# Kernel tuning notes

Measured on AMD Instinct MI355X. Metric: run time of the kernel, lower is better.

Reference implementation:

```python
"""Two-layer conditioned hybrid decoder trunk.

Layer 0 (even): adaLN-modulated RMSNorm, then ONE combined input projection
whose columns are split between a short gated convolution mixer (A, 8 channel
groups of 64) and an HGRN2 gated linear recurrence with state expansion
(B, 4 heads, 128x128 state per head, chunkwise form). The two outputs are
concatenated and sent through ONE output projection, followed by a gated
residual add and an adaLN-modulated squared-ReLU MLP.
Layer 1 (odd): adaLN-modulated RMSNorm, gMLP-style chunked spatial gating
(C, 4 head groups, 128x128 causal position-mixing matrix per group), gated
residual add, squared-ReLU MLP. A final RMSNorm closes the trunk.

Inputs: x (BATCH, SEQ, D_MODEL) float32, c (BATCH, D_MODEL) float32, params.
Output: (BATCH, SEQ, D_MODEL).
"""
import jax, jax.numpy as jnp
from jax import lax
import numpy as np

D_MODEL = 1024
BATCH = 8
SEQ = 4096
DEPTH = 2

N_EVEN = (DEPTH + 1) // 2
N_ODD = DEPTH // 2
EPS = 1e-6
A_WIDTH = D_MODEL // 2
CONV_WIDTH = 3
B_WIDTH = D_MODEL // 2
HG_HEADS = 4
HG_DK = B_WIDTH // HG_HEADS
HG_DV = B_WIDTH // HG_HEADS
HG_CHUNK = 64
IN0_SIZES = (A_WIDTH, A_WIDTH, A_WIDTH, B_WIDTH, B_WIDTH, B_WIDTH, B_WIDTH)
IN0_COLS = sum(IN0_SIZES)
IN0_SPLITS = tuple(int(s) for s in np.cumsum(IN0_SIZES)[:-1])
GM_WIDTH = D_MODEL
GM_GROUPS = 4
GM_CHUNK = 128
D_FF = 4 * D_MODEL


def rmsnorm(x, g):
    xf = x.astype(jnp.float32)
    inv = lax.rsqrt(jnp.mean(xf * xf, axis=-1, keepdims=True) + EPS)
    return (xf * inv).astype(x.dtype) * g


def layernorm(x, g, b):
    xf = x.astype(jnp.float32)
    mu = jnp.mean(xf, axis=-1, keepdims=True)
    xc = xf - mu
    inv = lax.rsqrt(jnp.mean(xc * xc, axis=-1, keepdims=True) + EPS)
    return (xc * inv).astype(x.dtype) * g + b


def ada_modulation(c, w, b):
    m = jnp.einsum('bd,de->be', jax.nn.silu(c), w) + b
    return jnp.split(m[:, None, :], 6, axis=-1)


def short_conv_mixer(gate_b, gate_c, h, w_conv, b_conv):
    z = gate_c * h
    s = z.shape[1]
    zp = jnp.pad(z, ((0, 0), (CONV_WIDTH - 1, 0), (0, 0)))
    conv = b_conv
    for tap in range(CONV_WIDTH):
        conv = conv + zp[:, tap:tap + s, :] * w_conv[tap]
    return gate_b * conv


def hgrn2_mixer(q, f_logit, i, g, lower_bound, gain):
    f32 = jnp.float32
    bsz, s, _ = q.shape
    n_chunks = s // HG_CHUNK
    lb = lower_bound.astype(f32)
    f = lb + (1.0 - lb) * jax.nn.sigmoid(f_logit.astype(f32))
    log_f = jnp.log(f)
    k = 1.0 - f

    def to_chunks(t, d):
        return t.reshape(bsz, n_chunks, HG_CHUNK, HG_HEADS, d).transpose(1, 0, 3, 2, 4)

    qc = to_chunks(q.astype(f32), HG_DK)
    kc = to_chunks(k, HG_DK)
    lfc = to_chunks(log_f, HG_DK)
    vc = to_chunks(i.astype(f32), HG_DV)
    causal = jnp.tril(jnp.ones((HG_CHUNK, HG_CHUNK), dtype=bool))[:, :, None]

    def step(state, inp):
        qb, kb, lfb, vb = inp
        cum = jnp.cumsum(lfb, axis=2)
        o_inter = jnp.einsum('bhck,bhkv->bhcv', qb * jnp.exp(cum), state)
        diff = cum[:, :, :, None, :] - cum[:, :, None, :, :]
        decay = jnp.exp(jnp.where(causal, diff, -jnp.inf))
        scores = jnp.einsum('bhtk,bhtsk,bhsk->bhts', qb, decay, kb)
        o_intra = jnp.einsum('bhts,bhsv->bhtv', scores, vb)
        last = cum[:, :, -1:, :]
        k_dec = kb * jnp.exp(last - cum)
        new_state = (jnp.exp(last[:, :, 0, :])[..., None] * state
                     + jnp.einsum('bhck,bhcv->bhkv', k_dec, vb))
        return new_state, o_inter + o_intra

    s0 = jnp.zeros((bsz, HG_HEADS, HG_DK, HG_DV), f32)
    _, o = lax.scan(step, s0, (qc, kc, lfc, vc))
    o = o.transpose(1, 0, 3, 2, 4).reshape(bsz, s, HG_HEADS, HG_DV)
    o = o * lax.rsqrt(jnp.mean(o * o, axis=-1, keepdims=True) + EPS)
    o = o.reshape(bsz, s, HG_HEADS * HG_DV) * gain.astype(f32) * jax.nn.silu(g.astype(f32))
    return o.astype(q.dtype)


def spatial_gating_mixer(z, ln_g, ln_b, w_s, b_s):
    u, v = jnp.split(z, 2, axis=-1)
    v = layernorm(v, ln_g, ln_b)
    bsz, s, e = v.shape
    vc = v.reshape(bsz, s // GM_CHUNK, GM_CHUNK, GM_GROUPS, e // GM_GROUPS)
    mask = jnp.tril(jnp.ones((GM_CHUNK, GM_CHUNK), dtype=w_s.dtype))
    w = w_s * mask
    mixed = jnp.einsum('gts,bnsgd->bntgd', w, vc) + b_s.T[None, None, :, :, None]
    return u * mixed.reshape(bsz, s, e)


def setup_inputs(seed: int = 0) -> dict:
    key = jax.random.key(seed)
    ks = jax.random.split(key, 24)
    nrm = jax.random.normal
    D = D_MODEL
    inp = {}
    inp["x"] = nrm(ks[0], (BATCH, SEQ, D), jnp.float32)
    inp["c"] = nrm(ks[1], (BATCH, D), jnp.float32)
    inp["ada_w"] = nrm(ks[2], (DEPTH, D, 6 * D), jnp.float32) * D ** -0.5
    inp["ada_b"] = nrm(ks[3], (DEPTH, 6 * D), jnp.float32) * 0.02
    inp["norm_mix_g"] = 1.0 + 0.02 * nrm(ks[4], (DEPTH, D), jnp.float32)
    inp["norm_ffn_g"] = 1.0 + 0.02 * nrm(ks[5], (DEPTH, D), jnp.float32)
    inp["w_in0"] = nrm(ks[6], (N_EVEN, D, IN0_COLS), jnp.float32) * D ** -0.5
    inp["conv_w"] = nrm(ks[7], (N_EVEN, CONV_WIDTH, A_WIDTH), jnp.float32) * CONV_WIDTH ** -0.5
    inp["conv_b"] = 0.02 * nrm(ks[8], (N_EVEN, A_WIDTH), jnp.float32)
    inp["hg_lb"] = 0.5 * nrm(ks[9], (DEPTH + 1, B_WIDTH), jnp.float32)
    inp["hg_gain"] = 1.0 + 0.02 * nrm(ks[10], (N_EVEN, B_WIDTH), jnp.float32)
    inp["w_out0"] = nrm(ks[11], (N_EVEN, A_WIDTH + B_WIDTH, D), jnp.float32) * (A_WIDTH + B_WIDTH) ** -0.5
    inp["w_in1"] = nrm(ks[12], (N_ODD, D, 2 * GM_WIDTH), jnp.float32) * D ** -0.5
    inp["b_in1"] = 0.02 * nrm(ks[13], (N_ODD, 2 * GM_WIDTH), jnp.float32)
    inp["gm_ln_g"] = 1.0 + 0.02 * nrm(ks[14], (N_ODD, GM_WIDTH), jnp.float32)
    inp["gm_ln_b"] = 0.02 * nrm(ks[15], (N_ODD, GM_WIDTH), jnp.float32)
    inp["gm_ws"] = nrm(ks[16], (N_ODD, GM_GROUPS, GM_CHUNK, GM_CHUNK), jnp.float32) * GM_CHUNK ** -0.5
    inp["gm_bs"] = 1.0 + 0.02 * nrm(ks[17], (N_ODD, GM_GROUPS, GM_CHUNK), jnp.float32)
    inp["w_out1"] = nrm(ks[18], (N_ODD, GM_WIDTH, D), jnp.float32) * GM_WIDTH ** -0.5
    inp["w_ff1"] = nrm(ks[19], (DEPTH, D, D_FF), jnp.float32) * D ** -0.5
    inp["w_ff2"] = nrm(ks[20], (DEPTH, D_FF, D), jnp.float32) * D_FF ** -0.5
    inp["final_g"] = 1.0 + 0.02 * nrm(ks[21], (D,), jnp.float32)
    return inp


def reference(x, c, ada_w, ada_b, norm_mix_g, norm_ffn_g, w_in0, conv_w, conv_b,
              hg_lb, hg_gain, w_out0, w_in1, b_in1, gm_ln_g, gm_ln_b, gm_ws, gm_bs,
              w_out1, w_ff1, w_ff2, final_g):
    lower_bounds = jnp.cumsum(jax.nn.softmax(hg_lb.astype(jnp.float32), axis=0), axis=0)
    for layer in range(DEPTH):
        sh1, sc1, g1, sh2, sc2, g2 = ada_modulation(c, ada_w[layer], ada_b[layer])
        h = rmsnorm(x, norm_mix_g[layer]) * (1.0 + sc1) + sh1
        j = layer // 2
        if layer % 2 == 0:
            p = jnp.einsum('bsd,de->bse', h, w_in0[j])
            a_b, a_c, a_h, b_q, b_f, b_i, b_g = jnp.split(p, IN0_SPLITS, axis=-1)
            y_a = short_conv_mixer(a_b, a_c, a_h, conv_w[j], conv_b[j])
            y_b = hgrn2_mixer(b_q, b_f, b_i, b_g, lower_bounds[layer], hg_gain[j])
            y = jnp.einsum('bse,ed->bsd', jnp.concatenate([y_a, y_b], axis=-1), w_out0[j])
        else:
            z = jax.nn.gelu(jnp.einsum('bsd,de->bse', h, w_in1[j]) + b_in1[j])
            y = spatial_gating_mixer(z, gm_ln_g[j], gm_ln_b[j], gm_ws[j], gm_bs[j])
            y = jnp.einsum('bse,ed->bsd', y, w_out1[j])
        x = x + g1 * y
        h = rmsnorm(x, norm_ffn_g[layer]) * (1.0 + sc2) + sh2
        hid = jnp.square(jax.nn.relu(jnp.einsum('bsd,df->bsf', h, w_ff1[layer])))
        x = x + g2 * jnp.einsum('bsf,fd->bsd', hid, w_ff2[layer])
    return rmsnorm(x, final_g)
```

## Files before the change

### kernel.hip

```cpp
#include <hip/hip_runtime.h>
#include <hip/hip_cooperative_groups.h>
#include <cstdio>
#include <cstdint>
namespace cg = cooperative_groups;
namespace pg8 {
#define PG8_LAS __attribute__((address_space(3)))
typedef unsigned short bf16_t;
typedef short bf16x8 __attribute__((ext_vector_type(8)));
typedef float f32x4 __attribute__((ext_vector_type(4)));
typedef unsigned u32x4 __attribute__((ext_vector_type(4)));
constexpr int BM = 256, BK = 64, HALF = 128, HTB = HALF * BK * 2  , STAGE_BYTES = 8 * HTB, NXCD = 8, WGM = 8;

__host__ __device__ __forceinline__ int lds_byte(int r, int c) { const int st = (r >> 4) * 2 + (c >> 5), rr = r & 15, cc = c & 31, ob = rr * 64 + cc * 2; return st * 1024 + (ob ^ (((ob >> 9) & 1) << 5)); }
__host__ __device__ __forceinline__ void stage_rc(int b, int& R, int& C) { const int st = b / 1024, sb = b % 1024, swz = sb ^ (((sb >> 9) & 1) << 5); R = (st >> 1) * 16 + swz / 64; C = (st & 1) * 32 + (swz % 64) / 2; }
__host__ __device__ __forceinline__ int perm32(int rho) { const int n = rho >> 4, i = rho & 15; return 8 * (i >> 2) + 4 * n + (i & 3); }

struct Unit { int pm, pn; };
struct Gemm { const bf16_t* A; const bf16_t* Bt; int M, N, K; };

struct StaticOrder {
    int nM, nN, nwg, G, c;
    __host__ __device__ void init(int M, int N, int G_, int c_) { nM = M / BM; nN = N / BM; nwg = nM * nN; G = G_; c = c_; }
    __host__ __device__ bool next(int i, Unit& u) const {
        const long L = (long)i * G + c; if (L >= nwg) return false;
// ... 19 lines not shown
        const int row0 = u.pm * BM + wr * 64 + fr; const int col0 = u.pn * BM + wc * 32 + 8 * fq;
        f32x4 bv[2][2];
#pragma unroll
        for (int bj = 0; bj < 2; ++bj)
#pragma unroll
            for (int n = 0; n < 2; ++n) bv[bj][n] = bias ? *(const f32x4*)(bias + col0 + bj * HALF + 4 * n) : (f32x4){0.f, 0.f, 0.f, 0.f};
#pragma unroll
        for (int ai = 0; ai < 2; ++ai)
#pragma unroll
            for (int m = 0; m < 4; ++m) { bf16_t* rowp = O + (size_t)(row0 + ai * HALF + m * 16) * ldc + col0;
#pragma unroll
                for (int bj = 0; bj < 2; ++bj) { f32x4 v0 = acc[ai][bj][m][0] + bv[bj][0], v1 = acc[ai][bj][m][1] + bv[bj][1];
                    if (ACT == 1) {
#pragma unroll
                        for (int i = 0; i < 4; ++i) { v0[i] = gelu_tanh(v0[i]); v1[i] = gelu_tanh(v1[i]); } }
                    if (ACT == 2) {
#pragma unroll
                        for (int i = 0; i < 4; ++i) { const float a = fmaxf(v0[i], 0.f), b = fmaxf(v1[i], 0.f); v0[i] = a * a; v1[i] = b * b; } }
                    u32x4 w; w.x = cvt_pk_bf16(v0[0], v0[1]); w.y = cvt_pk_bf16(v0[2], v0[3]); w.z = cvt_pk_bf16(v1[0], v1[1]); w.w = cvt_pk_bf16(v1[2], v1[3]);
                    *(u32x4*)(rowp + bj * HALF) = w; } }
    }
};
struct EpiResGate {
    static constexpr bool PERM = false, AFTER_DRAIN = false;
    const float* base; float* out; const float* gate;
    __device__ __forceinline__ void operator()(const f32x4 (&acc)[2][2][4][2], const Unit& u, int wr, int wc, int fr, int fq) const {
        const int row0 = u.pm * BM + wr * 64 + fr; const int col0 = u.pn * BM + wc * 32 + 4 * fq; const int b = u.pm >> 4;
        f32x4 gv[2][2];
#pragma unroll
        for (int bj = 0; bj < 2; ++bj)
#pragma unroll
            for (int n = 0; n < 2; ++n) gv[bj][n] = *(const f32x4*)(gate + (size_t)b * 6144 + col0 + bj * HALF + n * 16);
#pragma unroll
        for (int ai = 0; ai < 2; ++ai)
#pragma unroll
            for (int m = 0; m < 4; ++m) { const size_t off = (size_t)(row0 + ai * HALF + m * 16) * 1024 + col0;
#pragma unroll
                for (int bj = 0; bj < 2; ++bj)
#pragma unroll
                    for (int n = 0; n < 2; ++n) { const f32x4 bs = *(const f32x4*)(base + off + bj * HALF + n * 16);
                        *(f32x4*)(out + off + bj * HALF + n * 16) = bs + gv[bj][n] * acc[ai][bj][m][n]; }
                asm volatile("" ::: "memory"); }
    }
};
template <class Epi, class Sched, bool ALIGN_EPI = false, bool SP2 = false>
__device__ __forceinline__ void gemm_phase(PG8_LAS unsigned char* lds, const Gemm g, const Sched& S, const Epi& E) {
    const int tid = threadIdx.x, wid = __builtin_amdgcn_readfirstlane(tid >> 6), lane = tid & 63, wr = wid >> 2, wc = wid & 3, fr = lane & 15, fq = lane >> 4;
    const int K = g.K, nt = K / BK;
    unsigned voffA[2], voffB[2];
#pragma unroll
    for (int i = 0; i < 2; ++i) { int R, C; stage_rc(tid * 16 + i * 8192, R, C); const int Rb = Epi::PERM ? ((R & ~31) + perm32(R & 31)) : R;
        voffA[i] = (unsigned)(R * K + C) * 2u; voffB[i] = (unsigned)(Rb * K + C) * 2u; }
    const size_t kstep = (size_t)(BK * 2);
    const size_t hstep = (size_t)HALF * K * 2;
    const size_t tstep = 2 * hstep;
    const unsigned ldsw = (unsigned)wid * 1024u;
    const int aoff = lds_byte(wr * 64 + fr, fq * 8), boff = lds_byte(wc * 32 + fr, fq * 8);
#define PG8_SA(b, h) (((b) * 2 + (h)) * HTB)
#define PG8_SB(b, h) ((4 + (b) * 2 + (h)) * HTB)
#define PG8_STAGE(bufoff, gbase, voff) do { _Pragma("unroll") for (int _i = 0; _i < 2; ++_i) \
        __builtin_amdgcn_global_load_lds((const unsigned*)((const char*)(gbase) + (voff)[_i]), (PG8_LAS unsigned*)(lds + (bufoff) + ldsw + _i * 8192), 16, 0, 0); } while (0)
#define PG8_LDA(dst, b, h) do { _Pragma("unroll") for (int m = 0; m < 4; ++m) _Pragma("unroll") for (int k = 0; k < 2; ++k) dst[m][k] = *(const PG8_LAS bf16x8*)(lds + PG8_SA(b, h) + aoff + m * 2048 + k * 1024); } while (0)
#define PG8_LDB(dst, b, h) do { _Pragma("unroll") for (int n = 0; n < 2; ++n) _Pragma("unroll") for (int k = 0; k < 2; ++k) dst[n][k] = *(const PG8_LAS bf16x8*)(lds + PG8_SB(b, h) + boff + n * 2048 + k * 1024); } while (0)
#define PG8_MMA(ai, bj, At, Bt) do { __builtin_amdgcn_s_setprio(1); _Pragma("unroll") for (int m = 0; m < 4; ++m) _Pragma("unroll") for (int n = 0; n < 2; ++n) _Pragma("unroll") for (int k = 0; k < 2; ++k) \
        acc[ai][bj][m][n] = __builtin_amdgcn_mfma_f32_16x16x32_bf16(Bt[n][k], At[m][k], acc[ai][bj][m][n], 0, 0, 0); __builtin_amdgcn_s_setprio(0); } while (0)
#define PG8_WAIT_V(n) asm volatile("s_waitcnt vmcnt(" #n ")" ::: "memory")
#define PG8_WAIT_L(n) asm volatile("s_waitcnt lgkmcnt(" #n ")" ::: "memory")
#define PG8_BAR __builtin_amdgcn_s_barrier()
#define PG8_SCHED __builtin_amdgcn_sched_barrier(0)
    Unit cur, nxt; int ui = 0;
    if (!S.next(0, cur)) return;
    f32x4 acc[2][2][4][2];
#pragma unroll
    for (int a = 0; a < 2; ++a)
#pragma unroll
// ... 68 lines not shown
                    for (int n = 0; n < 2; ++n) acc[a][b][m][n] = (f32x4){0.f, 0.f, 0.f, 0.f};
        cur = nxt; cA = nA; cB = nB; ++ui;
        if constexpr (ALIGN_EPI) { if (wr == 1) PG8_BAR; }
    }
    PG8_WAIT_V(0);
    if constexpr (!ALIGN_EPI) { if (wr == 0) PG8_BAR; }
    PG8_BAR;
    if constexpr (Epi::AFTER_DRAIN) { E.fused(acc, cur, wr, wc, fr, fq, lds, wid, lane); S.done(cur); }
#undef PG8_SA
#undef PG8_SB
#undef PG8_STAGE
#undef PG8_LDA
#undef PG8_LDB
#undef PG8_MMA
#undef PG8_WAIT_V
#undef PG8_WAIT_L
#undef PG8_BAR
#undef PG8_SCHED
}
}
namespace mk {
#define LAS __attribute__((address_space(3)))
typedef unsigned short bf16;
typedef short bf16x8 __attribute__((ext_vector_type(8)));
typedef short s16x4 __attribute__((ext_vector_type(4)));
typedef float f32x4 __attribute__((ext_vector_type(4)));
typedef unsigned v4u __attribute__((ext_vector_type(4)));
typedef unsigned v2u __attribute__((ext_vector_type(2)));

constexpr int BATCH = 8, SEQ = 4096, D = 1024, M = BATCH * SEQ, FF = 4096, NIN0 = 3584, NIN1 = 2048;
constexpr int NT = 512;
constexpr float EPS = 1e-6f;
constexpr size_t MiB = 1u << 20;
constexpr size_t WS_MODP = 0;
constexpr size_t WS_MODF = 3 * MiB;
constexpr size_t WS_DEC = 4 * MiB;
constexpr size_t WS_BAR = 5 * MiB, BAR_ZERO_BYTES = 16384;
constexpr int MISC_OFF = 131072;
constexpr size_t WS_WIN0 = 8 * MiB, WS_WOUT0 = 15 * MiB, WS_WIN1 = 17 * MiB, WS_WOUT1 = 21 * MiB, WS_WFF1 = 23 * MiB, WS_WFF2 = 39 * MiB;
constexpr size_t WS_H = 56 * MiB;
constexpr size_t WS_P = 120 * MiB;
constexpr size_t WS_S = 376 * MiB;
constexpr size_t WS_END = 440 * MiB;
constexpr int LDS_BYTES = 147456;
constexpr int NPH = 18;

struct Args { const float* in[22]; float* out; unsigned char* ws; int ph_lo, ph_hi; };

__device__ __forceinline__ float bf2f(unsigned u) { return __builtin_bit_cast(float, u << 16); }
__device__ __forceinline__ float bflo(unsigned w) { return __builtin_bit_cast(float, w << 16); }
__device__ __forceinline__ float bfhi(unsigned w) { return __builtin_bit_cast(float, w & 0xffff0000u); }
__device__ __forceinline__ unsigned pk2(float lo, float hi) { return pg8::cvt_pk_bf16(lo, hi); }
__device__ __forceinline__ unsigned short f2bf(float f) { return (unsigned short)(pg8::cvt_pk_bf16(f, 0.f) & 0xffffu); }
__device__ __forceinline__ float wave_sum(float v) {
#pragma unroll
    for (int o = 1; o < 64; o <<= 1) v += __shfl_xor(v, o);
    return v;
}
__device__ __forceinline__ float sigmoidf_(float x) { return __builtin_amdgcn_rcpf(1.0f + __expf(-x)); }
__device__ __forceinline__ float siluf_(float x) { return x * sigmoidf_(x); }

__device__ __forceinline__ bf16x8 rowfrag(LAS const unsigned char* T, int pitchB, int r0, int k0, int fr, int fq) {
    return *(LAS const bf16x8*)(T + (r0 + fr) * pitchB + (k0 + 8 * fq) * 2);
}
typedef short v4i16_t __attribute__((ext_vector_type(4)));
__device__ __forceinline__ bf16x8 trfrag(LAS const unsigned char* T, int pitchB, int k0, int n0, int lane) {
    const int g = lane >> 4, q = (lane & 15) >> 2, pp = lane & 3;
    LAS const unsigned char* p0 = T + (k0 + 8 * g + q) * pitchB + (n0 + 4 * pp) * 2;
    const v4i16_t a = __builtin_amdgcn_ds_read_tr16_b64_v4i16((LAS v4i16_t*)p0);
    const v4i16_t b = __builtin_amdgcn_ds_read_tr16_b64_v4i16((LAS v4i16_t*)(p0 + 4 * pitchB));
    return (bf16x8){a.x, a.y, a.z, a.w, b.x, b.y, b.z, b.w};
}
#define MFMA16(a, b, c) __builtin_amdgcn_mfma_f32_16x16x32_bf16((a), (b), (c), 0, 0, 0)

#define XB_TMO      128
#define XB_XCNT(j)  (256  + 64 * (j))
// ... 35 lines not shown
}

__device__ __forceinline__ void xcd_barrier(const XcdBarrier& b) {
    asm volatile("s_waitcnt vmcnt(0)" ::: "memory");
    __syncthreads();
    if (threadIdx.x == 0) {
        unsigned* bar = b.bar;
        __builtin_amdgcn_s_waitcnt(0);
        unsigned nloc = b.st[0], nx = b.st[1];
        if (nloc == 0u) { xcd_barrier_complete(bar, b.x, nloc, nx); b.st[0] = nloc; b.st[1] = nx; }
        const unsigned old = xb_add(&bar[XB_XSUB(b.x)], 1u);
        const unsigned gen = old / nloc;
        if (old + 1u == (gen + 1u) * nloc) {
            __builtin_amdgcn_fence(__ATOMIC_RELEASE, "agent");
            asm volatile("s_waitcnt vmcnt(0)" ::: "memory");
            const unsigned og = xb_add(&bar[XB_TOP], 1u);
            const unsigned tg = og / nx;
            if (og + 1u == (tg + 1u) * nx) xb_add(&bar[XB_TOPGEN], 1u);
            else XB_SPIN(xb_ld(&bar[XB_TOPGEN]) == tg, bar);
            __builtin_amdgcn_fence(__ATOMIC_ACQUIRE, "agent");
            xb_add(&bar[XB_XGEN(b.x)], 1u);
            asm volatile("s_waitcnt vmcnt(0)" ::: "memory");
        } else {
            XB_SPIN(xb_ld(&bar[XB_XGEN(b.x)]) == gen, bar);
            __builtin_amdgcn_fence(__ATOMIC_ACQUIRE, "agent");
            asm volatile("s_waitcnt vmcnt(0)" ::: "memory");
        }
    }
    __syncthreads();
}

__device__ __forceinline__ void transpose_item(const float* W, int K, int N, bf16* WT, LAS float* scr, int item, int lane) {
    const int nblk = N / 32, kb = item / nblk, nb = item % nblk, k0 = 64 * kb, n0 = 32 * nb;
#pragma unroll 8
    for (int i = 0; i < 32; ++i) { const int kk = 2 * i + (lane >> 5); scr[kk * 33 + (lane & 31)] = W[(size_t)(k0 + kk) * N + n0 + (lane & 31)]; }
    asm volatile("s_waitcnt lgkmcnt(0)" ::: "memory");
    const int c = lane & 7;
#pragma unroll
    for (int j = 0; j < 4; ++j) { const int n = (lane >> 3) + 8 * j; const LAS float* s = scr + (8 * c) * 33 + n;
        v4u o; o.x = pk2(s[0 * 33], s[1 * 33]); o.y = pk2(s[2 * 33], s[3 * 33]); o.z = pk2(s[4 * 33], s[5 * 33]); o.w = pk2(s[6 * 33], s[7 * 33]);
        *(v4u*)(WT + (size_t)(n0 + n) * K + k0 + 8 * c) = o; }
    asm volatile("s_waitcnt lgkmcnt(0)" ::: "memory");
}
__device__ __forceinline__ void phase_prologue(const Args& a, LAS unsigned char* lds, int tid, int lane, int wave, int G) {
    LAS float* sc = (LAS float*)lds;
    const float* c = a.in[1];
    for (int i = tid; i < 8192; i += NT) sc[i] = siluf_(c[i]);
    __syncthreads();
    float* modp = (float*)(a.ws + WS_MODP);
    for (int it = blockIdx.x; it < 192; it += G) {
        const int l = it / 96, r = it % 96, ch = r / 12, eb = r % 12, e = eb * 512 + tid;
        const float* w = a.in[2] + ((size_t)l * 1024 + ch * 128) * 6144 + e;
        float acc0 = 0.f, acc1 = 0.f, acc2 = 0.f, acc3 = 0.f, acc4 = 0.f, acc5 = 0.f, acc6 = 0.f, acc7 = 0.f;
        const LAS float* s = sc + ch * 128;
#pragma unroll 8
        for (int d = 0; d < 128; ++d) { const float wv = w[(size_t)d * 6144];
            acc0 += s[d] * wv; acc1 += s[1024 + d] * wv; acc2 += s[2048 + d] * wv; acc3 += s[3072 + d] * wv;
            acc4 += s[4096 + d] * wv; acc5 += s[5120 + d] * wv; acc6 += s[6144 + d] * wv; acc7 += s[7168 + d] * wv; }
        float* o = modp + (size_t)((ch * 2 + l) * 8) * 6144 + e;
        o[0] = acc0; o[6144] = acc1; o[2 * 6144] = acc2; o[3 * 6144] = acc3; o[4 * 6144] = acc4; o[5 * 6144] = acc5; o[6 * 6144] = acc6; o[7 * 6144] = acc7;
    }
    __syncthreads();
    LAS float* scr = (LAS float*)(lds + 32768 + wave * 8704);
    const int gw = blockIdx.x * 8 + wave, NGW = G * 8;
    constexpr int I0 = 1792, I1 = 512, I2 = 1024, I3 = 512, I4 = 2048, I5 = 2048;
    constexpr int NITEMS = I0 + I1 + I2 + I3 + 2 * I4 + 2 * I5;
    for (int it = gw; it < NITEMS; it += NGW) {
        int r = it;
        if (r < I0) { transpose_item(a.in[6], 1024, NIN0, (bf16*)(a.ws + WS_WIN0), scr, r, lane); continue; } r -= I0;
        if (r < I1) { transpose_item(a.in[11], 1024, 1024, (bf16*)(a.ws + WS_WOUT0), scr, r, lane); continue; } r -= I1;
        if (r < I2) { transpose_item(a.in[12], 1024, NIN1, (bf16*)(a.ws + WS_WIN1), scr, r, lane); continue; } r -= I2;
        if (r < I3) { transpose_item(a.in[18], 1024, 1024, (bf16*)(a.ws + WS_WOUT1), scr, r, lane); continue; } r -= I3;
        if (r < 2 * I4) { const int l = r / I4; transpose_item(a.in[19] + (size_t)l * 1024 * 4096, 1024, 4096, (bf16*)(a.ws + WS_WFF1) + (size_t)l * 4096 * 1024, scr, r % I4, lane); continue; } r -= 2 * I4;
        { const int l = r / I5; transpose_item(a.in[20] + (size_t)l * 4096 * 1024, 4096, 1024, (bf16*)(a.ws + WS_WFF2) + (size_t)l * 1024 * 4096, scr, r % I5, lane); }
    }
}

template <bool PARTIAL>
__device__ __forceinline__ float modval(const Args& a, int l, int b, int idx) {
    if (PARTIAL) {
        const float* modp = (const float*)(a.ws + WS_MODP);
        float s = a.in[3][l * 6144 + idx];
#pragma unroll
        for (int ch = 0; ch < 8; ++ch) s += modp[(size_t)((ch * 2 + l) * 8 + b) * 6144 + idx];
        return s;
    } else {
        return ((const float*)(a.ws + WS_MODF))[(size_t)(l * 8 + b) * 6144 + idx];
    }
}
template <bool PARTIAL>
__device__ __forceinline__ void phase_norm(const Args& a, const float* xsrc, const float* gvec, int l, int jshift, int jscale, int tid, int lane, int wave, int G) {
    bf16* h = (bf16*)(a.ws + WS_H);
    if (PARTIAL) {
        float* modf = (float*)(a.ws + WS_MODF);
        for (int i = blockIdx.x * NT + tid; i < 2 * 8 * 6144; i += G * NT) { const int ll = i / 49152, bb = (i / 6144) % 8, idx = i % 6144; modf[i] = modval<true>(a, ll, bb, idx); }
    }
    for (int blk = blockIdx.x; blk < 256; blk += G) {
        const int b = blk >> 5;
        f32x4 gs[4], sh[4];
#pragma unroll
        for (int j = 0; j < 4; ++j) { const int col = lane * 4 + 256 * j;
#pragma unroll
            for (int i = 0; i < 4; ++i) { gs[j][i] = gvec[col + i] * (1.0f + modval<PARTIAL>(a, l, b, jscale * 1024 + col + i)); sh[j][i] = modval<PARTIAL>(a, l, b, jshift * 1024 + col + i); } }
        for (int r = wave; r < 128; r += 8) {
            const size_t m = (size_t)blk * 128 + r;
            const f32x4* xr = (const f32x4*)(xsrc + m * 1024) + lane;
            f32x4 v[4]; float ss = 0.f;
#pragma unroll
            for (int j = 0; j < 4; ++j) { v[j] = xr[64 * j]; ss += (v[j].x * v[j].x + v[j].y * v[j].y) + (v[j].z * v[j].z + v[j].w * v[j].w); }
            const float inv = 1.0f / sqrtf(wave_sum(ss) * (1.0f / 1024.0f) + EPS);
            v2u* o8 = (v2u*)(h + m * 1024) + lane;
#pragma unroll
            for (int j = 0; j < 4; ++j) { const f32x4 o = v[j] * inv * gs[j] + sh[j]; v2u w; w.x = pk2(o.x, o.y); w.y = pk2(o.z, o.w); o8[64 * j] = w; }
        }
    }
}
__device__ __forceinline__ void phase_final_norm(const Args& a, int lane, int wave, int G) {
    const float* g = a.in[21];
    f32x4 gs[4];
#pragma unroll
    for (int j = 0; j < 4; ++j) gs[j] = *(const f32x4*)(g + lane * 4 + 256 * j);
    for (int m = blockIdx.x * 8 + wave; m < M; m += G * 8) {
        f32x4* xr = (f32x4*)(a.out + (size_t)m * 1024) + lane;
        f32x4 v[4]; float ss = 0.f;
#pragma unroll
        for (int j = 0; j < 4; ++j) { v[j] = xr[64 * j]; ss += (v[j].x * v[j].x + v[j].y * v[j].y) + (v[j].z * v[j].z + v[j].w * v[j].w); }
        const float inv = 1.0f / sqrtf(wave_sum(ss) * (1.0f / 1024.0f) + EPS);
#pragma unroll
        for (int j = 0; j < 4; ++j) xr[64 * j] = v[j] * inv * gs[j];
    }
}

__device__ __forceinline__ void conv_mixer(const Args& a, int tid, int G) {
    const bf16* p = (const bf16*)(a.ws + WS_P); bf16* y = (bf16*)(a.ws + WS_H);
    const float* cw = a.in[7]; const float* cb = a.in[8];
    for (int it = blockIdx.x * NT + tid; it < M * 64; it += G * NT) {
        const int m = it >> 6, c0 = (it & 63) * 8, t = m & (SEQ - 1);
        const bf16* pr = p + (size_t)m * NIN0 + c0;
        float conv[8];
#pragma unroll
        for (int i = 0; i < 8; ++i) conv[i] = cb[c0 + i];
#pragma unroll
        for (int tap = 0; tap < 3; ++tap) {
            const int dt = 2 - tap;
            if (t - dt >= 0) {
                const v4u cc = *(const v4u*)(pr - (size_t)dt * NIN0 + 512), hh = *(const v4u*)(pr - (size_t)dt * NIN0 + 1024);
#pragma unroll
                for (int i = 0; i < 4; ++i) {
                    conv[2 * i] += cw[tap * 512 + c0 + 2 * i] * (bflo(cc[i]) * bflo(hh[i]));
                    conv[2 * i + 1] += cw[tap * 512 + c0 + 2 * i + 1] * (bfhi(cc[i]) * bfhi(hh[i]));
                }
            }
        }
        const v4u bb = *(const v4u*)pr;
        v4u o;
#pragma unroll
        for (int i = 0; i < 4; ++i) o[i] = pk2(bflo(bb[i]) * conv[2 * i], bfhi(bb[i]) * conv[2 * i + 1]);
        *(v4u*)(y + (size_t)m * 1024 + c0) = o;
    }
}
constexpr int HP = 272;
constexpr int HG_SEG = 0, HG_QD = 2048, HG_QR = 19456, HG_KR = 36864, HG_V = 54272, HG_S = 71680, HG_P = 106496, HG_O = 19456;
// ... 212 lines not shown
#pragma unroll
                for (int n = 0; n < 16; ++n) acc[n] = MFMA16(A, trfrag(lds + SG_V, SGVP, 32 * ks, 16 * n, lane), acc[n]);
            }
#pragma unroll
            for (int r = 0; r < 4; ++r) {
                const int t = 16 * wave + 4 * fq + r; const float bsv = bs[g * 128 + t];
                const bf16* ur = z + (size_t)(m0 + t) * NIN1 + g * 256 + fr; bf16* yr = y + (size_t)(m0 + t) * 1024 + g * 256 + fr;
#pragma unroll
                for (int n = 0; n < 16; ++n) yr[16 * n] = f2bf((acc[n][r] + bsv) * bf2f(ur[16 * n]));
            }
            __syncthreads();
        }
    }
}

#ifndef MK_N_LAUNCHES
#define MK_N_LAUNCHES 1
#endif

__global__ void __launch_bounds__(512, 2) fwd(Args a) {
    extern __shared__ __attribute__((aligned(16))) unsigned char lds_raw[];
    LAS unsigned char* lds = (LAS unsigned char*)lds_raw;
    cg::grid_group grid = cg::this_grid();
    volatile LAS unsigned* MISC = (volatile LAS unsigned*)(lds + MISC_OFF);
    if (threadIdx.x < 16) MISC[threadIdx.x] = 0u;
    __syncthreads();
    const XcdBarrier xbar = xcd_barrier_post((unsigned*)(a.ws + WS_BAR), MISC + 8);
    const int lo = a.ph_lo, hi = a.ph_hi;
#define IN(k) (lo <= (k) && (k) < hi)
#ifndef DBL_MASK
#define DBL_MASK 0
#endif
#define REP(k) _Pragma("unroll 1") for (int rep_ = 0; rep_ <= ((DBL_MASK >> (k)) & 1); ++rep_)
#define SEAM(k) do { if (IN(k) && IN((k) + 1)) { if ((k) == 0) grid.sync(); else xcd_barrier(xbar); } } while (0)
#define PHASE_VARS int tid = threadIdx.x; asm volatile("" : "+v"(tid)); int G = gridDim.x; asm volatile("" : "+s"(G)); \
    const int lane = tid & 63, wave = __builtin_amdgcn_readfirstlane(tid >> 6); (void)lane; (void)wave; \
    bf16* const H = (bf16*)(a.ws + WS_H); bf16* const P = (bf16*)(a.ws + WS_P); const float* const modf = (const float*)(a.ws + WS_MODF); (void)H; (void)P; (void)modf;
#define GEMM_RES(ph, l, ffn) if (IN(ph)) REP(ph) { PHASE_VARS \
        const bf16* Bt = (ffn) ? (const bf16*)(a.ws + WS_WFF2) + (size_t)(l) * 1024 * 4096 : (const bf16*)(a.ws + ((l) ? WS_WOUT1 : WS_WOUT0)); \
        pg8::Gemm g{(ffn) ? P : H, Bt, M, 1024, (ffn) ? 4096 : 1024}; pg8::StaticOrder S; S.init(M, 1024, G, (int)blockIdx.x); \
        pg8::EpiResGate E{(ph) == 6 ? a.in[0] : a.out, a.out, modf + (size_t)(l) * 8 * 6144 + ((ffn) ? 5 : 2) * 1024}; \
        pg8::gemm_phase<pg8::EpiResGate, pg8::StaticOrder, true, true>(lds, g, S, E); } SEAM(ph);
#define GEMM_FF1(ph, l) if (IN(ph)) REP(ph) { PHASE_VARS \
        pg8::Gemm g{H, (const bf16*)(a.ws + WS_WFF1) + (size_t)(l) * 4096 * 1024, M, FF, 1024}; pg8::StaticOrder S; S.init(M, FF, G, (int)blockIdx.x); \
        pg8::EpiBf16<2> E{P, FF, nullptr}; \
        pg8::gemm_phase<pg8::EpiBf16<2>, pg8::StaticOrder, true, true>(lds, g, S, E); } SEAM(ph);
#define NORM(ph, l, ffn) if (IN(ph)) REP(ph) { PHASE_VARS \
        phase_norm<false>(a, a.out, ((ffn) ? a.in[5] : a.in[4]) + (l) * 1024, (l), (ffn) ? 3 : 0, (ffn) ? 4 : 1, tid, lane, wave, G); } SEAM(ph);

    if (IN(0)) REP(0) { PHASE_VARS phase_prologue(a, lds, tid, lane, wave, G); } SEAM(0);
    if (IN(1)) REP(1) { PHASE_VARS phase_norm<true>(a, a.in[0], a.in[4], 0, 0, 1, tid, lane, wave, G); } SEAM(1);
    if (IN(2)) REP(2) { PHASE_VARS
        pg8::Gemm g{H, (const bf16*)(a.ws + WS_WIN0), M, NIN0, 1024}; pg8::StaticOrder S; S.init(M, NIN0, G, (int)blockIdx.x);
        pg8::EpiBf16<0> E{P, NIN0, nullptr};
        pg8::gemm_phase<pg8::EpiBf16<0>, pg8::StaticOrder, true, true>(lds, g, S, E); } SEAM(2);
    if (IN(3)) REP(3) { PHASE_VARS conv_mixer(a, tid, G); hg_pass_a(a, lds, tid, lane, wave, G); } SEAM(3);
    if (IN(4)) REP(4) { PHASE_VARS hg_pass_b(a, tid, G); } SEAM(4);
    if (IN(5)) REP(5) { PHASE_VARS hg_pass_c(a, lds, tid, lane, wave, G); } SEAM(5);
    GEMM_RES(6, 0, false)
    NORM(7, 0, true)
    GEMM_FF1(8, 0)
    GEMM_RES(9, 0, true)
    NORM(10, 1, false)
    if (IN(11)) REP(11) { PHASE_VARS
        pg8::Gemm g{H, (const bf16*)(a.ws + WS_WIN1), M, NIN1, 1024}; pg8::StaticOrder S; S.init(M, NIN1, G, (int)blockIdx.x);
        pg8::EpiBf16<1> E{P, NIN1, a.in[13]};
        pg8::gemm_phase<pg8::EpiBf16<1>, pg8::StaticOrder, true, true>(lds, g, S, E); } SEAM(11);
    if (IN(12)) REP(12) { PHASE_VARS phase_sgu(a, lds, tid, lane, wave, G); } SEAM(12);
    GEMM_RES(13, 1, false)
    NORM(14, 1, true)
    GEMM_FF1(15, 1)
    GEMM_RES(16, 1, true)
    if (IN(17)) REP(17) { PHASE_VARS phase_final_norm(a, lane, wave, G); }
}
}

extern "C" void kernel_launch(void* const* d_in, const int* in_sizes, int n_in, void* d_out, int out_size, void* d_ws, size_t ws_size, hipStream_t stream) {
    using namespace mk;
    static int grid = 0;
    if (grid == 0) {
        if (n_in != 22 || out_size != M * D || ws_size < WS_END) { fprintf(stderr, "kernel_launch: unexpected shapes (n_in %d out %d ws %zu)\n", n_in, out_size, ws_size); grid = -1; return; }
        int dev = 0, cus = 0, per_cu = 0;
// ... 25 lines not shown
```

Baseline: 2.228 ms.

## Store residual stream in bf16, prefetch norm rows, split modulation GEMV finer

The residual stream moves from fp32 in the output buffer to a bf16 buffer in workspace, written by new bf16 residual-gate epilogues and read by new bf16 norm and final-norm phases, which roughly halves residual read/write traffic. The norm loops now software-prefetch the next row. The transpose staging loads and the residual epilogue loads are batched ahead of their stores. The modulation GEMV is split into 16 chunks instead of 8, and the first grid.sync is replaced by the XCD barrier plus an optional sync. Keeping the residual in bf16 lowers accuracy, and moving the modulation partials to 440 MiB enlarges the workspace.

```diff
diff --git a/kernel.hip b/kernel.hip
--- a/kernel.hip
+++ b/kernel.hip
@@ -75,15 +75,51 @@
 #pragma unroll
             for (int n = 0; n < 2; ++n) gv[bj][n] = *(const f32x4*)(gate + (size_t)b * 6144 + col0 + bj * HALF + n * 16);
 #pragma unroll
-        for (int ai = 0; ai < 2; ++ai)
+        for (int ai = 0; ai < 2; ++ai) {
+            f32x4 bs[4][2][2];
 #pragma unroll
             for (int m = 0; m < 4; ++m) { const size_t off = (size_t)(row0 + ai * HALF + m * 16) * 1024 + col0;
 #pragma unroll
                 for (int bj = 0; bj < 2; ++bj)
 #pragma unroll
-                    for (int n = 0; n < 2; ++n) { const f32x4 bs = *(const f32x4*)(base + off + bj * HALF + n * 16);
-                        *(f32x4*)(out + off + bj * HALF + n * 16) = bs + gv[bj][n] * acc[ai][bj][m][n]; }
-                asm volatile("" ::: "memory"); }
+                    for (int n = 0; n < 2; ++n) bs[m][bj][n] = *(const f32x4*)(base + off + bj * HALF + n * 16); }
+#pragma unroll
+            for (int m = 0; m < 4; ++m) { const size_t off = (size_t)(row0 + ai * HALF + m * 16) * 1024 + col0;
+#pragma unroll
+                for (int bj = 0; bj < 2; ++bj)
+#pragma unroll
+                    for (int n = 0; n < 2; ++n) *(f32x4*)(out + off + bj * HALF + n * 16) = bs[m][bj][n] + gv[bj][n] * acc[ai][bj][m][n]; }
+            asm volatile("" ::: "memory"); }
+    }
+};
+template <bool BASE_F32> struct EpiResGateBf {
+    static constexpr bool PERM = true, AFTER_DRAIN = false;
+    const void* base; bf16_t* out; const float* gate;
+    __device__ __forceinline__ void operator()(const f32x4 (&acc)[2][2][4][2], const Unit& u, int wr, int wc, int fr, int fq) const {
+        const int row0 = u.pm * BM + wr * 64 + fr; const int col0 = u.pn * BM + wc * 32 + 8 * fq; const int b = u.pm >> 4;
+        f32x4 gv[2][2];
+#pragma unroll
+        for (int bj = 0; bj < 2; ++bj)
+#pragma unroll
+            for (int n = 0; n < 2; ++n) gv[bj][n] = *(const f32x4*)(gate + (size_t)b * 6144 + col0 + bj * HALF + 4 * n);
+#pragma unroll
+        for (int ai = 0; ai < 2; ++ai) {
+            f32x4 bs[4][2][2];
+#pragma unroll
+            for (int m = 0; m < 4; ++m) { const size_t off = (size_t)(row0 + ai * HALF + m * 16) * 1024 + col0;
+#pragma unroll
+                for (int bj = 0; bj < 2; ++bj) {
+                    if (BASE_F32) { bs[m][bj][0] = *(const f32x4*)((const float*)base + off + bj * HALF); bs[m][bj][1] = *(const f32x4*)((const float*)base + off + bj * HALF + 4); }
+                    else { const u32x4 w = *(const u32x4*)((const bf16_t*)base + off + bj * HALF);
+                        bs[m][bj][0] = (f32x4){__builtin_bit_cast(float, w.x << 16), __builtin_bit_cast(float, w.x & 0xffff0000u), __builtin_bit_cast(float, w.y << 16), __builtin_bit_cast(float, w.y & 0xffff0000u)};
+                        bs[m][bj][1] = (f32x4){__builtin_bit_cast(float, w.z << 16), __builtin_bit_cast(float, w.z & 0xffff0000u), __builtin_bit_cast(float, w.w << 16), __builtin_bit_cast(float, w.w & 0xffff0000u)}; } } }
+#pragma unroll
+            for (int m = 0; m < 4; ++m) { const size_t off = (size_t)(row0 + ai * HALF + m * 16) * 1024 + col0;
+#pragma unroll
+                for (int bj = 0; bj < 2; ++bj) { const f32x4 v0 = bs[m][bj][0] + gv[bj][0] * acc[ai][bj][m][0], v1 = bs[m][bj][1] + gv[bj][1] * acc[ai][bj][m][1];
+                    u32x4 w; w.x = cvt_pk_bf16(v0[0], v0[1]); w.y = cvt_pk_bf16(v0[2], v0[3]); w.z = cvt_pk_bf16(v1[0], v1[1]); w.w = cvt_pk_bf16(v1[2], v1[3]);
+                    *(u32x4*)(out + off + bj * HALF) = w; } }
+            asm volatile("" ::: "memory"); }
     }
 };
 template <class Epi, class Sched, bool ALIGN_EPI = false, bool SP2 = false>
@@ -218,7 +254,8 @@
 constexpr int NT = 512;
 constexpr float EPS = 1e-6f;
 constexpr size_t MiB = 1u << 20;
-constexpr size_t WS_MODP = 0;
+constexpr size_t WS_MODP = 440 * MiB;
+constexpr int NCH = 16;
 constexpr size_t WS_MODF = 3 * MiB;
 constexpr size_t WS_DEC = 4 * MiB;
 constexpr size_t WS_BAR = 5 * MiB, BAR_ZERO_BYTES = 16384;
@@ -227,7 +264,8 @@
 constexpr size_t WS_H = 56 * MiB;
 constexpr size_t WS_P = 120 * MiB;
 constexpr size_t WS_S = 376 * MiB;
-constexpr size_t WS_END = 440 * MiB;
+constexpr size_t WS_XR = 376 * MiB;
+constexpr size_t WS_END = 448 * MiB;
 constexpr int LDS_BYTES = 147456;
 constexpr int NPH = 18;
 
@@ -329,8 +367,11 @@
 
 __device__ __forceinline__ void transpose_item(const float* W, int K, int N, bf16* WT, LAS float* scr, int item, int lane) {
     const int nblk = N / 32, kb = item / nblk, nb = item % nblk, k0 = 64 * kb, n0 = 32 * nb;
-#pragma unroll 8
-    for (int i = 0; i < 32; ++i) { const int kk = 2 * i + (lane >> 5); scr[kk * 33 + (lane & 31)] = W[(size_t)(k0 + kk) * N + n0 + (lane & 31)]; }
+    float tv[32];
+#pragma unroll
+    for (int i = 0; i < 32; ++i) tv[i] = W[(size_t)(k0 + 2 * i + (lane >> 5)) * N + n0 + (lane & 31)];
+#pragma unroll
+    for (int i = 0; i < 32; ++i) scr[(2 * i + (lane >> 5)) * 33 + (lane & 31)] = tv[i];
     asm volatile("s_waitcnt lgkmcnt(0)" ::: "memory");
     const int c = lane & 7;
 #pragma unroll
@@ -345,13 +386,13 @@
     for (int i = tid; i < 8192; i += NT) sc[i] = siluf_(c[i]);
     __syncthreads();
     float* modp = (float*)(a.ws + WS_MODP);
-    for (int it = blockIdx.x; it < 192; it += G) {
-        const int l = it / 96, r = it % 96, ch = r / 12, eb = r % 12, e = eb * 512 + tid;
-        const float* w = a.in[2] + ((size_t)l * 1024 + ch * 128) * 6144 + e;
+    for (int it = blockIdx.x; it < 2 * NCH * 12; it += G) {
+        const int l = it / (NCH * 12), r = it % (NCH * 12), ch = r / 12, eb = r % 12, e = eb * 512 + tid;
+        const float* w = a.in[2] + ((size_t)l * 1024 + ch * 64) * 6144 + e;
         float acc0 = 0.f, acc1 = 0.f, acc2 = 0.f, acc3 = 0.f, acc4 = 0.f, acc5 = 0.f, acc6 = 0.f, acc7 = 0.f;
-        const LAS float* s = sc + ch * 128;
-#pragma unroll 8
-        for (int d = 0; d < 128; ++d) { const float wv = w[(size_t)d * 6144];
+        const LAS float* s = sc + ch * 64;
+#pragma unroll 16
+        for (int d = 0; d < 64; ++d) { const float wv = w[(size_t)d * 6144];
             acc0 += s[d] * wv; acc1 += s[1024 + d] * wv; acc2 += s[2048 + d] * wv; acc3 += s[3072 + d] * wv;
             acc4 += s[4096 + d] * wv; acc5 += s[5120 + d] * wv; acc6 += s[6144 + d] * wv; acc7 += s[7168 + d] * wv; }
         float* o = modp + (size_t)((ch * 2 + l) * 8) * 6144 + e;
@@ -379,7 +420,7 @@
         const float* modp = (const float*)(a.ws + WS_MODP);
         float s = a.in[3][l * 6144 + idx];
 #pragma unroll
-        for (int ch = 0; ch < 8; ++ch) s += modp[(size_t)((ch * 2 + l) * 8 + b) * 6144 + idx];
+        for (int ch = 0; ch < NCH; ++ch) s += modp[(size_t)((ch * 2 + l) * 8 + b) * 6144 + idx];
         return s;
     } else {
         return ((const float*)(a.ws + WS_MODF))[(size_t)(l * 8 + b) * 6144 + idx];
@@ -399,12 +440,19 @@
         for (int j = 0; j < 4; ++j) { const int col = lane * 4 + 256 * j;
 #pragma unroll
             for (int i = 0; i < 4; ++i) { gs[j][i] = gvec[col + i] * (1.0f + modval<PARTIAL>(a, l, b, jscale * 1024 + col + i)); sh[j][i] = modval<PARTIAL>(a, l, b, jshift * 1024 + col + i); } }
+        const float* xb = xsrc + (size_t)blk * 128 * 1024;
+        f32x4 nx[4];
+#pragma unroll
+        for (int j = 0; j < 4; ++j) nx[j] = ((const f32x4*)(xb + (size_t)wave * 1024) + lane)[64 * j];
         for (int r = wave; r < 128; r += 8) {
             const size_t m = (size_t)blk * 128 + r;
-            const f32x4* xr = (const f32x4*)(xsrc + m * 1024) + lane;
             f32x4 v[4]; float ss = 0.f;
 #pragma unroll
-            for (int j = 0; j < 4; ++j) { v[j] = xr[64 * j]; ss += (v[j].x * v[j].x + v[j].y * v[j].y) + (v[j].z * v[j].z + v[j].w * v[j].w); }
+            for (int j = 0; j < 4; ++j) { v[j] = nx[j]; ss += (v[j].x * v[j].x + v[j].y * v[j].y) + (v[j].z * v[j].z + v[j].w * v[j].w); }
+            if (r + 8 < 128) {
+#pragma unroll
+                for (int j = 0; j < 4; ++j) nx[j] = ((const f32x4*)(xb + (size_t)(r + 8) * 1024) + lane)[64 * j];
+            }
             const float inv = 1.0f / sqrtf(wave_sum(ss) * (1.0f / 1024.0f) + EPS);
             v2u* o8 = (v2u*)(h + m * 1024) + lane;
 #pragma unroll
@@ -412,19 +460,60 @@
         }
     }
 }
+__device__ __forceinline__ void unpack8(const v4u w, float (&x)[16], int o) {
+#pragma unroll
+    for (int i = 0; i < 4; ++i) { x[o + 2 * i] = bflo(w[i]); x[o + 2 * i + 1] = bfhi(w[i]); }
+}
+__device__ __forceinline__ void phase_norm_bf(const Args& a, const float* gvec, int l, int jshift, int jscale, int tid, int lane, int wave, int G) {
+    bf16* h = (bf16*)(a.ws + WS_H); const bf16* xr = (const bf16*)(a.ws + WS_XR);
+    for (int blk = blockIdx.x; blk < 256; blk += G) {
+        const int b = blk >> 5;
+        float gs[16], sh[16];
+#pragma unroll
+        for (int j = 0; j < 2; ++j)
+#pragma unroll
+            for (int i = 0; i < 8; ++i) { const int col = lane * 8 + 512 * j + i; gs[8 * j + i] = gvec[col] * (1.0f + modval<false>(a, l, b, jscale * 1024 + col)); sh[8 * j + i] = modval<false>(a, l, b, jshift * 1024 + col); }
+        const bf16* xb = xr + (size_t)blk * 128 * 1024 + lane * 8;
+        v4u n0 = *(const v4u*)(xb + (size_t)wave * 1024), n1 = *(const v4u*)(xb + (size_t)wave * 1024 + 512);
+        for (int r = wave; r < 128; r += 8) {
+            float x[16]; unpack8(n0, x, 0); unpack8(n1, x, 8);
+            if (r + 8 < 128) { n0 = *(const v4u*)(xb + (size_t)(r + 8) * 1024); n1 = *(const v4u*)(xb + (size_t)(r + 8) * 1024 + 512); }
+            float ss = 0.f;
+#pragma unroll
+            for (int i = 0; i < 16; ++i) ss += x[i] * x[i];
+            const float inv = 1.0f / sqrtf(wave_sum(ss) * (1.0f / 1024.0f) + EPS);
+            bf16* ho = h + ((size_t)blk * 128 + r) * 1024 + lane * 8;
+#pragma unroll
+            for (int j = 0; j < 2; ++j) { v4u w;
+#pragma unroll
+                for (int i = 0; i < 4; ++i) w[i] = pk2(x[8 * j + 2 * i] * inv * gs[8 * j + 2 * i] + sh[8 * j + 2 * i], x[8 * j + 2 * i + 1] * inv * gs[8 * j + 2 * i + 1] + sh[8 * j + 2 * i + 1]);
+                *(v4u*)(ho + 512 * j) = w; }
+        }
+    }
+}
 __device__ __forceinline__ void phase_final_norm(const Args& a, int lane, int wave, int G) {
-    const float* g = a.in[21];
-    f32x4 gs[4];
-#pragma unroll
-    for (int j = 0; j < 4; ++j) gs[j] = *(const f32x4*)(g + lane * 4 + 256 * j);
-    for (int m = blockIdx.x * 8 + wave; m < M; m += G * 8) {
-        f32x4* xr = (f32x4*)(a.out + (size_t)m * 1024) + lane;
-        f32x4 v[4]; float ss = 0.f;
-#pragma unroll
-        for (int j = 0; j < 4; ++j) { v[j] = xr[64 * j]; ss += (v[j].x * v[j].x + v[j].y * v[j].y) + (v[j].z * v[j].z + v[j].w * v[j].w); }
+    const float* g = a.in[21]; const bf16* xr = (const bf16*)(a.ws + WS_XR);
+    float gs[16];
+#pragma unroll
+    for (int j = 0; j < 2; ++j)
+#pragma unroll
+        for (int i = 0; i < 8; ++i) gs[8 * j + i] = g[lane * 8 + 512 * j + i];
+    int m = blockIdx.x * 8 + wave;
+    v4u n0 = (v4u){0u, 0u, 0u, 0u}, n1 = n0;
+    if (m < M) { n0 = *(const v4u*)(xr + (size_t)m * 1024 + lane * 8); n1 = *(const v4u*)(xr + (size_t)m * 1024 + lane * 8 + 512); }
+    for (; m < M; m += G * 8) {
+        float x[16]; unpack8(n0, x, 0); unpack8(n1, x, 8);
+        if (m + G * 8 < M) { n0 = *(const v4u*)(xr + (size_t)(m + G * 8) * 1024 + lane * 8); n1 = *(const v4u*)(xr + (size_t)(m + G * 8) * 1024 + lane * 8 + 512); }
+        float ss = 0.f;
+#pragma unroll
+        for (int i = 0; i < 16; ++i) ss += x[i] * x[i];
         const float inv = 1.0f / sqrtf(wave_sum(ss) * (1.0f / 1024.0f) + EPS);
-#pragma unroll
-        for (int j = 0; j < 4; ++j) xr[64 * j] = v[j] * inv * gs[j];
+        float* o = a.out + (size_t)m * 1024 + lane * 8;
+#pragma unroll
+        for (int j = 0; j < 2; ++j) {
+            *(f32x4*)(o + 512 * j) = (f32x4){x[8 * j] * inv * gs[8 * j], x[8 * j + 1] * inv * gs[8 * j + 1], x[8 * j + 2] * inv * gs[8 * j + 2], x[8 * j + 3] * inv * gs[8 * j + 3]};
+            *(f32x4*)(o + 512 * j + 4) = (f32x4){x[8 * j + 4] * inv * gs[8 * j + 4], x[8 * j + 5] * inv * gs[8 * j + 5], x[8 * j + 6] * inv * gs[8 * j + 6], x[8 * j + 7] * inv * gs[8 * j + 7]};
+        }
     }
 }
 
@@ -703,22 +792,25 @@
 #define DBL_MASK 0
 #endif
 #define REP(k) _Pragma("unroll 1") for (int rep_ = 0; rep_ <= ((DBL_MASK >> (k)) & 1); ++rep_)
-#define SEAM(k) do { if (IN(k) && IN((k) + 1)) { if ((k) == 0) grid.sync(); else xcd_barrier(xbar); } } while (0)
+#define SEAM(k) do { if (IN(k) && IN((k) + 1)) { xcd_barrier(xbar); } } while (0)
 #define PHASE_VARS int tid = threadIdx.x; asm volatile("" : "+v"(tid)); int G = gridDim.x; asm volatile("" : "+s"(G)); \
     const int lane = tid & 63, wave = __builtin_amdgcn_readfirstlane(tid >> 6); (void)lane; (void)wave; \
     bf16* const H = (bf16*)(a.ws + WS_H); bf16* const P = (bf16*)(a.ws + WS_P); const float* const modf = (const float*)(a.ws + WS_MODF); (void)H; (void)P; (void)modf;
 #define GEMM_RES(ph, l, ffn) if (IN(ph)) REP(ph) { PHASE_VARS \
         const bf16* Bt = (ffn) ? (const bf16*)(a.ws + WS_WFF2) + (size_t)(l) * 1024 * 4096 : (const bf16*)(a.ws + ((l) ? WS_WOUT1 : WS_WOUT0)); \
         pg8::Gemm g{(ffn) ? P : H, Bt, M, 1024, (ffn) ? 4096 : 1024}; pg8::StaticOrder S; S.init(M, 1024, G, (int)blockIdx.x); \
-        pg8::EpiResGate E{(ph) == 6 ? a.in[0] : a.out, a.out, modf + (size_t)(l) * 8 * 6144 + ((ffn) ? 5 : 2) * 1024}; \
-        pg8::gemm_phase<pg8::EpiResGate, pg8::StaticOrder, true, true>(lds, g, S, E); } SEAM(ph);
+        if ((ph) == 6) { pg8::EpiResGateBf<true> E{a.in[0], (bf16*)(a.ws + WS_XR), modf + (size_t)(l) * 8 * 6144 + ((ffn) ? 5 : 2) * 1024}; \
+            pg8::gemm_phase<pg8::EpiResGateBf<true>, pg8::StaticOrder, true, true>(lds, g, S, E); } \
+        else { pg8::EpiResGateBf<false> E{a.ws + WS_XR, (bf16*)(a.ws + WS_XR), modf + (size_t)(l) * 8 * 6144 + ((ffn) ? 5 : 2) * 1024}; \
+            pg8::gemm_phase<pg8::EpiResGateBf<false>, pg8::StaticOrder, true, true>(lds, g, S, E); } } SEAM(ph);
 #define GEMM_FF1(ph, l) if (IN(ph)) REP(ph) { PHASE_VARS \
         pg8::Gemm g{H, (const bf16*)(a.ws + WS_WFF1) + (size_t)(l) * 4096 * 1024, M, FF, 1024}; pg8::StaticOrder S; S.init(M, FF, G, (int)blockIdx.x); \
         pg8::EpiBf16<2> E{P, FF, nullptr}; \
         pg8::gemm_phase<pg8::EpiBf16<2>, pg8::StaticOrder, true, true>(lds, g, S, E); } SEAM(ph);
 #define NORM(ph, l, ffn) if (IN(ph)) REP(ph) { PHASE_VARS \
-        phase_norm<false>(a, a.out, ((ffn) ? a.in[5] : a.in[4]) + (l) * 1024, (l), (ffn) ? 3 : 0, (ffn) ? 4 : 1, tid, lane, wave, G); } SEAM(ph);
-
+        phase_norm_bf(a, ((ffn) ? a.in[5] : a.in[4]) + (l) * 1024, (l), (ffn) ? 3 : 0, (ffn) ? 4 : 1, tid, lane, wave, G); } SEAM(ph);
+
+    if (a.ph_hi > NPH) grid.sync();
     if (IN(0)) REP(0) { PHASE_VARS phase_prologue(a, lds, tid, lane, wave, G); } SEAM(0);
     if (IN(1)) REP(1) { PHASE_VARS phase_norm<true>(a, a.in[0], a.in[4], 0, 0, 1, tid, lane, wave, G); } SEAM(1);
     if (IN(2)) REP(2) { PHASE_VARS
```

Result: faster. 2.051 ms (-7.9%).
